# Kernel tuning notes

Hardware: AMD Instinct MI355X
Metric: run time of the kernel (lower is better)

## Reference

```python
"""Hybrid decoder trunk: 4 layers of an interleaved + parallel hybrid with Hymba-style meta tokens.

Even layers: RG-LRU (Griffin) and chunked gated linear attention (GLA) run as parallel head
groups behind one combined input projection and one output projection. Odd layers: multi-head
latent attention (DeepSeek-V3 MLA) with a decoupled rotary key. Every branch is gated
Mamba-block style by a SiLU path of its own width. Pre-RMSNorm, plain residual adds, final RMSNorm.

Inputs : x (BATCH, SEQ, D_MODEL) float32, positions (BATCH, SEQ) int32, learned parameters.
Output : (BATCH, SEQ, D_MODEL); the 16 prepended meta tokens are dropped.
"""
import jax, jax.numpy as jnp
from jax import lax
import numpy as np

D_MODEL = 1024
BATCH = 8
SEQ = 2048
DEPTH = 4

N_META = 16
EPS = 1e-6
RNN_WIDTH = D_MODEL
RNN_BLOCKS = 8
RNN_BLOCK = RNN_WIDTH // RNN_BLOCKS
CONV_WIDTH = 4
RGLRU_C = 8.0
GLA_HEADS = 4
GLA_DK = D_MODEL // 2 // GLA_HEADS
GLA_DV = D_MODEL // GLA_HEADS
GLA_GATE_RANK = 16
GLA_TAU = 16.0
GLA_CHUNK = 64
MLA_HEADS = 16
MLA_NOPE = 64
MLA_ROPE = 32
MLA_V = 64
MLA_Q_RANK = D_MODEL // 2
MLA_KV_RANK = D_MODEL // 4
ROPE_BASE = 10000.0
Q_BLOCK = 128

N_AB = (DEPTH + 1) // 2
N_C = DEPTH // 2

EVEN_SPLITS = (RNN_WIDTH, RNN_WIDTH, GLA_HEADS * GLA_DK, GLA_HEADS * GLA_DK,
               GLA_HEADS * GLA_DV, GLA_GATE_RANK, GLA_HEADS * GLA_DV)
EVEN_IN = sum(EVEN_SPLITS)
EVEN_MIX = RNN_WIDTH + GLA_HEADS * GLA_DV
ODD_SPLITS = (MLA_Q_RANK, MLA_KV_RANK, MLA_ROPE, MLA_HEADS * MLA_V)
ODD_IN = sum(ODD_SPLITS)
ODD_MIX = MLA_HEADS * MLA_V


def _split(t, sizes):
    idx = np.cumsum(sizes)[:-1].tolist()
    return jnp.split(t, idx, axis=-1)


def rmsnorm(x, g):
    xf = x.astype(jnp.float32)
    y = xf * lax.rsqrt(jnp.mean(xf * xf, axis=-1, keepdims=True) + EPS)
    return (y * g.astype(jnp.float32)).astype(x.dtype)


def apply_rope(x, cos, sin):
    xf = x.astype(jnp.float32)
    x1, x2 = jnp.split(xf, 2, axis=-1)
    return jnp.concatenate([x1 * cos - x2 * sin, x2 * cos + x1 * sin], axis=-1).astype(x.dtype)


def causal_conv(x, w, b):
    T = x.shape[1]
    xp = jnp.pad(x, ((0, 0), (CONV_WIDTH - 1, 0), (0, 0)))
    y = xp[:, 0:T] * w[0]
    for k in range(1, CONV_WIDTH):
        y = y + xp[:, k:k + T] * w[k]
    return y + b


def rglru(x, gate_a_w, gate_a_b, gate_x_w, gate_x_b, lam):
    B, T, _ = x.shape
    xf = x.astype(jnp.float32)
    xb = xf.reshape(B, T, RNN_BLOCKS, RNN_BLOCK)
    r = jax.nn.sigmoid(jnp.einsum('btgi,gij->btgj', xb, gate_a_w.astype(jnp.float32)).reshape(B, T, RNN_WIDTH)
                       + gate_a_b.astype(jnp.float32))
    i = jax.nn.sigmoid(jnp.einsum('btgi,gij->btgj', xb, gate_x_w.astype(jnp.float32)).reshape(B, T, RNN_WIDTH)
                       + gate_x_b.astype(jnp.float32))
    log_a = -RGLRU_C * r * jax.nn.softplus(-lam.astype(jnp.float32))
    a = jnp.exp(log_a)
    u = jnp.sqrt(-jnp.expm1(2.0 * log_a)) * (i * xf)

    def combine(e1, e2):
        a1, b1 = e1
        a2, b2 = e2
        return a1 * a2, a2 * b1 + b2

    _, h = lax.associative_scan(combine, (a, u), axis=1)
    return h.astype(x.dtype)


def gla_chunked(q, k, v, log_alpha):
    B, T, H, DK = q.shape
    DV = v.shape[-1]
    dtype = v.dtype
    pad = (-N_META) % GLA_CHUNK
    padf = lambda t: jnp.pad(t.astype(jnp.float32), ((0, 0), (pad, 0), (0, 0), (0, 0)))
    q, k, v, la = padf(q), padf(k), padf(v), padf(log_alpha)
    Tp = T + pad
    N = Tp // GLA_CHUNK

    def chunks(t):
        return t.reshape(B, N, GLA_CHUNK, H, t.shape[-1]).transpose(1, 0, 3, 2, 4)

    q, k, v, la = chunks(q), chunks(k), chunks(v), chunks(la)
    b = jnp.cumsum(la, axis=3)
    b_last = b[:, :, :, -1:, :]
    q_dec = q * jnp.exp(b)
    k_inv = k * jnp.exp(-b)
    k_end = k * jnp.exp(b_last - b)
    causal = jnp.tril(jnp.ones((GLA_CHUNK, GLA_CHUNK), dtype=bool))
    s = jnp.where(causal, jnp.einsum('nbhcd,nbhsd->nbhcs', q_dec, k_inv), 0.0)
    o_intra = jnp.einsum('nbhcs,nbhse->nbhce', s, v)

    def step(S, inp):
        qd, ke, vv, bl = inp
        o = jnp.einsum('bhcd,bhde->bhce', qd, S)
        S = jnp.exp(bl)[:, :, 0, :, None] * S + jnp.einsum('bhcd,bhce->bhde', ke, vv)
        return S, o

    S0 = jnp.zeros((B, H, DK, DV), jnp.float32)
    _, o_inter = lax.scan(step, S0, (q_dec, k_end, v, b_last))
    o = (o_intra + o_inter).transpose(1, 0, 3, 2, 4).reshape(B, Tp, H, DV)[:, pad:]
    return o.astype(dtype)


def ab_mixer(h, w_in, conv_w, conv_b, gate_a_w, gate_a_b, gate_x_w, gate_x_b, lam,
             alpha_w, alpha_b, gla_norm, w_out):
    B, T, _ = h.shape
    xa, ga, q, k, v, ad, gb = _split(h @ w_in, EVEN_SPLITS)
    ya = rglru(causal_conv(xa, conv_w, conv_b), gate_a_w, gate_a_b, gate_x_w, gate_x_b, lam)
    ya = ya * jax.nn.silu(ga)
    q = q.reshape(B, T, GLA_HEADS, GLA_DK) * (GLA_DK ** -0.5)
    k = k.reshape(B, T, GLA_HEADS, GLA_DK)
    v = v.reshape(B, T, GLA_HEADS, GLA_DV)
    log_alpha = jax.nn.log_sigmoid((ad @ alpha_w + alpha_b).astype(jnp.float32)) / GLA_TAU
    log_alpha = log_alpha.reshape(B, T, GLA_HEADS, GLA_DK)
    ob = rmsnorm(gla_chunked(q, k, v, log_alpha), gla_norm).reshape(B, T, GLA_HEADS * GLA_DV)
    ob = ob * jax.nn.silu(gb)
    return jnp.concatenate([ya, ob], axis=-1) @ w_out


def causal_mla_attention(q_nope, q_rope, k_nope, k_rope, v):
    T = q_nope.shape[1]
    Tp = -(-T // Q_BLOCK) * Q_BLOCK
    padt = lambda t: jnp.pad(t, ((0, 0), (0, Tp - T)) + ((0, 0),) * (t.ndim - 2))
    q_nope, q_rope, k_nope, k_rope, v = map(padt, (q_nope, q_rope, k_nope, k_rope, v))
    scale = (MLA_NOPE + MLA_ROPE) ** -0.5
    outs = []
    for n in range(Tp // Q_BLOCK):
        q0, q1 = n * Q_BLOCK, (n + 1) * Q_BLOCK
        s = (jnp.einsum('bqhd,bkhd->bhqk', q_nope[:, q0:q1], k_nope[:, :q1])
             + jnp.einsum('bqhr,bkr->bhqk', q_rope[:, q0:q1], k_rope[:, :q1]))
        s = s.astype(jnp.float32) * scale
        qi = jnp.arange(q0, q1)[:, None]
        ki = jnp.arange(q1)[None, :]
        s = jnp.where(ki <= qi, s, -jnp.inf)
        p = jax.nn.softmax(s, axis=-1).astype(v.dtype)
        outs.append(jnp.einsum('bhqk,bkhd->bqhd', p, v[:, :q1]))
    return jnp.concatenate(outs, axis=1)[:, :T]


def mla_mixer(h, w_in, q_norm, w_q_up, kv_norm, w_kv_up, w_out, cos, sin):
    B, T, _ = h.shape
    cq, ckv, k_rope, gate = _split(h @ w_in, ODD_SPLITS)
    q = (rmsnorm(cq, q_norm) @ w_q_up).reshape(B, T, MLA_HEADS, MLA_NOPE + MLA_ROPE)
    q_nope, q_rope = q[..., :MLA_NOPE], q[..., MLA_NOPE:]
    kv = (rmsnorm(ckv, kv_norm) @ w_kv_up).reshape(B, T, MLA_HEADS, MLA_NOPE + MLA_V)
    k_nope, v = kv[..., :MLA_NOPE], kv[..., MLA_NOPE:]
    q_rope = apply_rope(q_rope, cos[:, :, None, :], sin[:, :, None, :])
    k_rope = apply_rope(k_rope, cos, sin)
    o = causal_mla_attention(q_nope, q_rope, k_nope, k_rope, v).reshape(B, T, ODD_MIX)
    return (o * jax.nn.silu(gate)) @ w_out


def setup_inputs(seed: int = 0) -> dict:
    key = jax.random.key(seed)
    ks = iter(jax.random.split(key, 32))
    nrm = lambda shape, scale: jax.random.normal(next(ks), shape, jnp.float32) * scale
    u = jax.random.uniform(next(ks), (N_AB, RNN_WIDTH), jnp.float32, 0.9, 0.999)
    s = u ** (1.0 / RGLRU_C)
    lam = jnp.log(s) - jnp.log1p(-s)
    return {
        "x": nrm((BATCH, SEQ, D_MODEL), 1.0),
        "positions": jnp.broadcast_to(jnp.arange(SEQ, dtype=jnp.int32)[None], (BATCH, SEQ)),
        "meta_tokens": nrm((N_META, D_MODEL), 1.0),
        "ab_norm": 1.0 + nrm((N_AB, D_MODEL), 0.1),
        "ab_w_in": nrm((N_AB, D_MODEL, EVEN_IN), D_MODEL ** -0.5),
        "ab_conv_w": nrm((N_AB, CONV_WIDTH, RNN_WIDTH), CONV_WIDTH ** -0.5),
        "ab_conv_b": nrm((N_AB, RNN_WIDTH), 0.01),
        "ab_gate_a_w": nrm((N_AB, RNN_BLOCKS, RNN_BLOCK, RNN_BLOCK), RNN_BLOCK ** -0.5),
        "ab_gate_a_b": nrm((N_AB, RNN_WIDTH), 0.01),
        "ab_gate_x_w": nrm((N_AB, RNN_BLOCKS, RNN_BLOCK, RNN_BLOCK), RNN_BLOCK ** -0.5),
        "ab_gate_x_b": nrm((N_AB, RNN_WIDTH), 0.01),
        "ab_lru_lambda": lam,
        "ab_alpha_w": nrm((N_AB, GLA_GATE_RANK, GLA_HEADS * GLA_DK), GLA_GATE_RANK ** -0.5),
        "ab_alpha_b": nrm((N_AB, GLA_HEADS * GLA_DK), 0.1),
        "ab_gla_norm": 1.0 + nrm((N_AB, GLA_DV), 0.1),
        "ab_w_out": nrm((N_AB, EVEN_MIX, D_MODEL), EVEN_MIX ** -0.5),
        "c_norm": 1.0 + nrm((N_C, D_MODEL), 0.1),
        "c_w_in": nrm((N_C, D_MODEL, ODD_IN), D_MODEL ** -0.5),
        "c_q_norm": 1.0 + nrm((N_C, MLA_Q_RANK), 0.1),
        "c_w_q_up": nrm((N_C, MLA_Q_RANK, MLA_HEADS * (MLA_NOPE + MLA_ROPE)), MLA_Q_RANK ** -0.5),
        "c_kv_norm": 1.0 + nrm((N_C, MLA_KV_RANK), 0.1),
        "c_w_kv_up": nrm((N_C, MLA_KV_RANK, MLA_HEADS * (MLA_NOPE + MLA_V)), MLA_KV_RANK ** -0.5),
        "c_w_out": nrm((N_C, ODD_MIX, D_MODEL), ODD_MIX ** -0.5),
        "final_norm": 1.0 + nrm((D_MODEL,), 0.1),
    }


def reference(x, positions, meta_tokens, ab_norm, ab_w_in, ab_conv_w, ab_conv_b, ab_gate_a_w,
              ab_gate_a_b, ab_gate_x_w, ab_gate_x_b, ab_lru_lambda, ab_alpha_w, ab_alpha_b,
              ab_gla_norm, ab_w_out, c_norm, c_w_in, c_q_norm, c_w_q_up, c_kv_norm, c_w_kv_up,
              c_w_out, final_norm):
    B = x.shape[0]
    meta = jnp.broadcast_to(meta_tokens.astype(x.dtype)[None], (B, N_META, D_MODEL))
    h = jnp.concatenate([meta, x], axis=1)
    meta_pos = jnp.broadcast_to(jnp.arange(N_META, dtype=positions.dtype)[None], (B, N_META))
    pos = jnp.concatenate([meta_pos, positions + N_META], axis=1)
    inv_freq = ROPE_BASE ** (-jnp.arange(0, MLA_ROPE, 2, dtype=jnp.float32) / MLA_ROPE)
    ang = pos.astype(jnp.float32)[..., None] * inv_freq
    cos, sin = jnp.cos(ang), jnp.sin(ang)
    for layer in range(DEPTH):
        j = layer // 2
        if layer % 2 == 0:
            h = h + ab_mixer(rmsnorm(h, ab_norm[j]), ab_w_in[j], ab_conv_w[j], ab_conv_b[j],
                             ab_gate_a_w[j], ab_gate_a_b[j], ab_gate_x_w[j], ab_gate_x_b[j],
                             ab_lru_lambda[j], ab_alpha_w[j], ab_alpha_b[j], ab_gla_norm[j],
                             ab_w_out[j])
        else:
            h = h + mla_mixer(rmsnorm(h, c_norm[j]), c_w_in[j], c_q_norm[j], c_w_q_up[j],
                              c_kv_norm[j], c_w_kv_up[j], c_w_out[j], cos, sin)
    h = rmsnorm(h, final_norm)
    return h[:, N_META:]
```

## Files before the change

### kernel.hip

```cpp
#include <hip/hip_runtime.h>
#include <hip/hip_cooperative_groups.h>
#include <cstdio>
#include <cmath>
namespace cg = cooperative_groups;

typedef unsigned short bf16_t;
typedef short bf16x8 __attribute__((ext_vector_type(8)));
typedef float f32x4 __attribute__((ext_vector_type(4)));
typedef unsigned u32x4 __attribute__((ext_vector_type(4)));
typedef unsigned u32x2 __attribute__((ext_vector_type(2)));

constexpr int T_ = 2064;
constexpr int M_ = 8 * T_;
constexpr int TP_ = 2112;
constexpr float EPS_ = 1e-6f;
constexpr int SMEM_BYTES = 75776;
constexpr float QSCALE_MLA = 0.10206207261596575f * 1.4426950408889634f;

constexpr size_t W_PER_J = 11796480;
constexpr size_t W_IN_E = 0, W_OUT_E = 5373952, W_IN_O = 7471104, W_Q = 9437184, W_KV = 10223616, W_O = 10747904;

struct Params {
  const float* x; const int* positions; const float* meta;
  const float *ab_norm, *ab_w_in, *ab_conv_w, *ab_conv_b, *ab_gate_a_w, *ab_gate_a_b, *ab_gate_x_w, *ab_gate_x_b,
// ... 482 lines not shown
      issue(ra0, rb0, rx0);
      compute(0);
      store(ra1, rb1, rx1, 1);
      __syncthreads();
      issue(ra1, rb1, rx1);
      compute(1);
      c_kt += 2;
      if (c_kt == nk) { c_kt = 0; tile_end(); }
      store(ra0, rb0, rx0, 0);
      __syncthreads();
    }
  }
  __syncthreads();
}

__device__ __forceinline__ void gla_decay_unit(const Params& p, const WS& ws, int j, int u) {
  const int c = u % 33; const int bh = u / 33; const int hd = bh & 3, b = bh >> 2;
  bf16_t* Qs = (bf16_t*)smem;
  bf16_t* Ks = Qs + 64 * 136;
  float* ADs = (float*)(smem + 2 * 64 * 136 * 2);
  float* HT = ADs + 64 * 16;
  const int tid = opaque_tid();
  const int tbase = 64 * c - 48;
#pragma unroll
  for (int i = 0; i < 4; ++i) {
    const int ci = tid + 256 * i; const int row = ci >> 4, ch = ci & 15; const int t = tbase + row;
    u32x4 qv = (u32x4){0, 0, 0, 0}, kv = (u32x4){0, 0, 0, 0};
    if (t >= 0) {
      qv = *(const u32x4*)(ws.Q + (size_t)(b * T_ + t) * 512 + hd * 128 + ch * 8);
      kv = *(const u32x4*)(ws.K + (size_t)(b * T_ + t) * 512 + hd * 128 + ch * 8);
    }
    *(u32x4*)(Qs + row * 136 + ch * 8) = qv;
    *(u32x4*)(Ks + row * 136 + ch * 8) = kv;
    const int t2 = tbase + (ci >> 4);
    ADs[ci] = t2 >= 0 ? bf2f(ws.AD[(size_t)(b * T_ + t2) * 16 + (ci & 15)]) : 0.f;
  }
  const int d = tid & 127, half = tid >> 7;
  float aw[16];
#pragma unroll
  for (int r = 0; r < 16; ++r) aw[r] = p.ab_alpha_w[(size_t)(j * 16 + r) * 512 + hd * 128 + d];
  const float abias = p.ab_alpha_b[j * 512 + hd * 128 + d];
  __syncthreads();
  float cs[32];
  float run = 0.f;
#pragma unroll
  for (int ii = 0; ii < 32; ++ii) {
    const int row = half * 32 + ii;
    float xv = abias;
#pragma unroll
    for (int r4 = 0; r4 < 4; ++r4) {
      const float4 a4 = *(const float4*)(ADs + row * 16 + r4 * 4);
      xv += a4.x * aw[r4 * 4] + a4.y * aw[r4 * 4 + 1] + a4.z * aw[r4 * 4 + 2] + a4.w * aw[r4 * 4 + 3];
    }
    float la = (fminf(xv, 0.f) - __logf(1.f + __expf(-fabsf(xv)))) * 0.0625f;
    if (tbase + row < 0) la = 0.f;
    run += la;
    cs[ii] = run;
  }
  HT[half * 128 + d] = run;
  __syncthreads();
  const float off = half ? HT[d] : 0.f;
  const float blast = HT[d] + HT[128 + d];
#pragma unroll
  for (int ii = 0; ii < 32; ++ii) {
    const int row = half * 32 + ii;
    const float bb = cs[ii] + off;
    const float eb = __expf(bb), ebi = __expf(-bb);
    Qs[row * 136 + d] = f2bf(bf2f(Qs[row * 136 + d]) * eb);
    Ks[row * 136 + d] = f2bf(bf2f(Ks[row * 136 + d]) * ebi);
  }
  if (half == 0) ws.BL[(size_t)((b * 4 + hd) * 33 + c) * 128 + d] = __expf(blast);
  __syncthreads();
#pragma unroll
  for (int i = 0; i < 4; ++i) {
    const int ci = tid + 256 * i; const int row = ci >> 4, ch = ci & 15; const int t = tbase + row;
    if (t >= 0) {
      *(u32x4*)(ws.Q + (size_t)(b * T_ + t) * 512 + hd * 128 + ch * 8) = *(const u32x4*)(Qs + row * 136 + ch * 8);
      *(u32x4*)(ws.K + (size_t)(b * T_ + t) * 512 + hd * 128 + ch * 8) = *(const u32x4*)(Ks + row * 136 + ch * 8);
    }
  }
  __syncthreads();
}

__device__ __forceinline__ void gla_unit(const Params& p, const WS& ws, int u, bool dry = false) {
  const int sl = u & 7; const int bh = u >> 3; const int hd = bh & 3, b = bh >> 2;
  bf16_t* QDs = (bf16_t*)smem;
  bf16_t* KIs = QDs + 64 * 136;
  bf16_t* KIT = KIs + 64 * 136;
  bf16_t* VTs = KIT + 128 * 72;
  bf16_t* STs = VTs + 32 * 72;
  bf16_t* Ps = STs + 32 * 136;
  const int tid = opaque_tid(), lane = tid & 63, w = tid >> 6, lr = lane & 15, lq = lane >> 4;
  for (int i = tid; i < 32 * 136 / 2; i += 256) ((unsigned*)STs)[i] = 0u;
  f32x4 sacc[2][2];
#pragma unroll
  for (int a = 0; a < 2; ++a)
#pragma unroll
    for (int bb = 0; bb < 2; ++bb) sacc[a][bb] = (f32x4){0.f, 0.f, 0.f, 0.f};
  u32x4 qrA[4], krA[4], vrA, qrB[4], krB[4], vrB;
  float eblA[2], eblB[2];
  const float* BLp = ws.BL + (size_t)((b * 4 + hd) * 33) * 128;
  auto prefetch = [&](int c, u32x4 (&qr)[4], u32x4 (&kr)[4], u32x4& vr, float (&ebl)[2]) {
    const int tbase = 64 * c - 48;
#pragma unroll
    for (int i = 0; i < 4; ++i) {
      const int ci = tid + 256 * i; const int row = ci >> 4, ch = ci & 15; const int t = tbase + row;
      qr[i] = (u32x4){0, 0, 0, 0}; kr[i] = (u32x4){0, 0, 0, 0};
      if (t >= 0) {
        qr[i] = *(const u32x4*)(ws.Q + (size_t)(b * T_ + t) * 512 + hd * 128 + ch * 8);
        kr[i] = *(const u32x4*)(ws.K + (size_t)(b * T_ + t) * 512 + hd * 128 + ch * 8);
      }
    }
    {
      const int row = tid >> 2, ch = tid & 3; const int t = tbase + row;
      vr = (u32x4){0, 0, 0, 0};
      if (t >= 0) vr = *(const u32x4*)(ws.V + (size_t)(b * T_ + t) * 1024 + hd * 256 + sl * 32 + ch * 8);
    }
    ebl[0] = BLp[c * 128 + 16 * (2 * w) + lr];
    ebl[1] = BLp[c * 128 + 16 * (2 * w + 1) + lr];
  };
  prefetch(0, qrA, krA, vrA, eblA);
  prefetch(1, qrB, krB, vrB, eblB);
  auto body = [&](int c, u32x4 (&qr)[4], u32x4 (&kr)[4], u32x4& vr, float (&ebl)[2]) {
#pragma unroll
    for (int i = 0; i < 4; ++i) {
      const int ci = tid + 256 * i; const int row = ci >> 4, ch = ci & 15;
      *(u32x4*)(QDs + row * 136 + ch * 8) = qr[i];
      *(u32x4*)(KIs + row * 136 + ch * 8) = kr[i];
      const unsigned kk[4] = {kr[i].x, kr[i].y, kr[i].z, kr[i].w};
#pragma unroll
      for (int e = 0; e < 4; ++e) {
        KIT[(ch * 8 + 2 * e) * 72 + (row ^ ((ch & 7) << 3))] = (bf16_t)(kk[e] & 0xffffu);
        KIT[(ch * 8 + 2 * e + 1) * 72 + (row ^ ((ch & 7) << 3))] = (bf16_t)(kk[e] >> 16);
      }
    }
    {
      const int row = tid >> 2, ch = tid & 3;
      const unsigned vv[4] = {vr.x, vr.y, vr.z, vr.w};
#pragma unroll
      for (int e = 0; e < 4; ++e) {
        VTs[(ch * 8 + 2 * e) * 72 + (row ^ (ch << 3))] = (bf16_t)(vv[e] & 0xffffu);
        VTs[(ch * 8 + 2 * e + 1) * 72 + (row ^ (ch << 3))] = (bf16_t)(vv[e] >> 16);
      }
    }
    const float eb0 = ebl[0], eb1 = ebl[1];
    __syncthreads();
    if (c + 2 < 33) prefetch(c + 2, qr, kr, vr, ebl);
    bf16x8 xq[4];
#pragma unroll
    for (int ks = 0; ks < 4; ++ks) xq[ks] = *(const bf16x8*)(QDs + (16 * w + lr) * 136 + 32 * ks + 8 * lq);
    const int irow = 16 * w + lr;
#pragma unroll
    for (int mt = 0; mt < 4; ++mt) {
      u32x2 pk = (u32x2){0u, 0u};
      if (mt <= w) {
        f32x4 a = (f32x4){0.f, 0.f, 0.f, 0.f};
#pragma unroll
        for (int ks = 0; ks < 4; ++ks) {
          const bf16x8 kf = *(const bf16x8*)(KIs + (16 * mt + lr) * 136 + 32 * ks + 8 * lq);
          a = MFMA16(kf, xq[ks], a);
        }
        const int ip = 16 * mt + 4 * lq;
        const float v0 = (ip + 0 <= irow) ? a[0] : 0.f, v1 = (ip + 1 <= irow) ? a[1] : 0.f;
        const float v2 = (ip + 2 <= irow) ? a[2] : 0.f, v3 = (ip + 3 <= irow) ? a[3] : 0.f;
        pk.x = cvt_pk_bf16(v0, v1); pk.y = cvt_pk_bf16(v2, v3);
      }
      *(u32x2*)(Ps + irow * 72 + 16 * mt + 4 * lq) = pk;
    }
    __syncthreads();
    f32x4 oacc[2];
    oacc[0] = (f32x4){0.f, 0.f, 0.f, 0.f}; oacc[1] = (f32x4){0.f, 0.f, 0.f, 0.f};
#pragma unroll
    for (int ks = 0; ks < 2; ++ks) {
      if (2 * ks <= w) {
        const bf16x8 pb = *(const bf16x8*)(Ps + irow * 72 + 32 * ks + 8 * lq);
#pragma unroll
        for (int mt = 0; mt < 2; ++mt) {
          const bf16x8 vf = *(const bf16x8*)(VTs + (16 * mt + lr) * 72 + (((4 * ks + lq) ^ (((16 * mt + lr) >> 3) & 3)) << 3));
          oacc[mt] = MFMA16(vf, pb, oacc[mt]);
        }
      }
    }
#pragma unroll
    for (int ks = 0; ks < 4; ++ks)
#pragma unroll
      for (int mt = 0; mt < 2; ++mt) {
        const bf16x8 sf = *(const bf16x8*)(STs + (16 * mt + lr) * 136 + 32 * ks + 8 * lq);
        oacc[mt] = MFMA16(sf, xq[ks], oacc[mt]);
      }
    {
      const int t = 64 * c - 48 + irow;
      float sq = 0.f;
#pragma unroll
      for (int mt = 0; mt < 2; ++mt) sq += oacc[mt][0] * oacc[mt][0] + oacc[mt][1] * oacc[mt][1] + oacc[mt][2] * oacc[mt][2] + oacc[mt][3] * oacc[mt][3];
      sq += __shfl_xor(sq, 16); sq += __shfl_xor(sq, 32);
      if (t >= 0 && !dry) {
        const size_t row = (size_t)(b * T_ + t);
#pragma unroll
        for (int mt = 0; mt < 2; ++mt) {
          u32x2 pk; pk.x = cvt_pk_bf16(oacc[mt][0], oacc[mt][1]); pk.y = cvt_pk_bf16(oacc[mt][2], oacc[mt][3]);
          *(u32x2*)(ws.V + row * 1024 + hd * 256 + sl * 32 + 16 * mt + 4 * lq) = pk;
        }
        if (lq == 0) ws.SSQ[row * 32 + hd * 8 + sl] = sq;
      }
    }
    __syncthreads();
#pragma unroll
    for (int ntl = 0; ntl < 2; ++ntl) {
#pragma unroll
      for (int ks = 0; ks < 2; ++ks) {
        const bf16x8 kf = *(const bf16x8*)(KIT + (16 * (2 * w + ntl) + lr) * 72 + (((4 * ks + lq) ^ (((16 * (2 * w + ntl) + lr) >> 3) & 7)) << 3));
#pragma unroll
        for (int mt = 0; mt < 2; ++mt) {
          const bf16x8 vf = *(const bf16x8*)(VTs + (16 * mt + lr) * 72 + (((4 * ks + lq) ^ (((16 * mt + lr) >> 3) & 3)) << 3));
          sacc[mt][ntl] = MFMA16(vf, kf, sacc[mt][ntl]);
        }
      }
      const float e = ntl ? eb1 : eb0;
#pragma unroll
      for (int mt = 0; mt < 2; ++mt) {
        sacc[mt][ntl] = scale4(sacc[mt][ntl], e);
#pragma unroll
        for (int jj = 0; jj < 4; ++jj) STs[(16 * mt + 4 * lq + jj) * 136 + 16 * (2 * w + ntl) + lr] = f2bf(sacc[mt][ntl][jj]);
      }
    }
    __syncthreads();
  };
#pragma unroll 1
  for (int c = 0; c < 33; c += 2) {
    body(c, qrA, krA, vrA, eblA);
    if (c + 1 < 33) body(c + 1, qrB, krB, vrB, eblB);
  }
}

__device__ __forceinline__ void rglru_unit(const Params& p, const WS& ws, int j, int u, bool dry = false) {
  const int jq = u & 3, g = (u >> 2) & 7, b = u >> 5;
  bf16_t* XC = (bf16_t*)smem;
  bf16_t* WG = XC + 64 * 136;
  float* AUa = (float*)(smem + 34816);
  float* AUu = AUa + 64 * 33;
  float* SEGA = AUu + 64 * 33;
  float* SEGH = SEGA + 256;
  float* CARRY = SEGH + 256;
  const int tid = opaque_tid(), lane = tid & 63, w = tid >> 6, lr = lane & 15, lq = lane >> 4;
#pragma unroll 4
  for (int i = 0; i < 32; ++i) {
    const int e = tid + 256 * i;
    const int gate = e >> 12, k = (e >> 5) & 127, n = e & 31;
    const float* gw = gate ? p.ab_gate_x_w : p.ab_gate_a_w;
    WG[(gate * 32 + n) * 136 + k] = f2bf(gw[((size_t)(j * 8 + g) * 128 + k) * 128 + 32 * jq + n]);
  }
  if (tid < 32) CARRY[tid] = 0.f;
  const int cc = tid & 15, rb = 4 * (tid >> 4);
  float cw[4][8], cb[8];
#pragma unroll
  for (int e = 0; e < 8; ++e) {
    cb[e] = p.ab_conv_b[j * 1024 + 128 * g + 8 * cc + e];
#pragma unroll
    for (int k = 0; k < 4; ++k) cw[k][e] = p.ab_conv_w[(size_t)(j * 4 + k) * 1024 + 128 * g + 8 * cc + e];
  }
  float ba[2][4], bx[2][4], sp[2][4];
#pragma unroll
  for (int mt = 0; mt < 2; ++mt)
#pragma unroll
    for (int jj = 0; jj < 4; ++jj) {
      const int ch = j * 1024 + 128 * g + 32 * jq + 16 * mt + 4 * lq + jj;
      ba[mt][jj] = p.ab_gate_a_b[ch]; bx[mt][jj] = p.ab_gate_x_b[ch];
      sp[mt][jj] = 8.f * log1pf(__expf(-p.ab_lam[ch]));
    }
  const int sc = tid & 31, ssg = tid >> 5;
  u32x4 xinA[7], xinB[7];
  bf16_t gavA[8], gavB[8];
  auto prefetch = [&](int tile, u32x4 (&xin)[7], bf16_t (&gav)[8]) {
    const int t0 = 64 * tile;
#pragma unroll
    for (int m = 0; m < 7; ++m) {
      const int tt = t0 + rb - 3 + m;
      xin[m] = (u32x4){0, 0, 0, 0};
      if (tt >= 0 && tt < T_) xin[m] = *(const u32x4*)(ws.XA + (size_t)(b * T_ + tt) * 1024 + 128 * g + 8 * cc);
    }
#pragma unroll
    for (int i = 0; i < 8; ++i) {
      const int t = t0 + 8 * ssg + i;
      gav[i] = 0;
      if (t < T_) gav[i] = ws.GA[(size_t)(b * T_ + t) * 1024 + 128 * g + 32 * jq + sc];
    }
  };
  prefetch(0, xinA, gavA);
  prefetch(1, xinB, gavB);
  __syncthreads();
  auto body = [&](int tile, u32x4 (&xin)[7], bf16_t (&gav)[8]) {
    const int t0 = 64 * tile;
#pragma unroll
    for (int r = 0; r < 4; ++r) {
      float y[8];
#pragma unroll
      for (int e = 0; e < 8; ++e) y[e] = cb[e];
#pragma unroll
      for (int k = 0; k < 4; ++k) {
        const u32x4 xv = xin[r + k];
        y[0] += cw[k][0] * bflo(xv.x); y[1] += cw[k][1] * bfhi(xv.x);
        y[2] += cw[k][2] * bflo(xv.y); y[3] += cw[k][3] * bfhi(xv.y);
        y[4] += cw[k][4] * bflo(xv.z); y[5] += cw[k][5] * bfhi(xv.z);
        y[6] += cw[k][6] * bflo(xv.w); y[7] += cw[k][7] * bfhi(xv.w);
      }
      u32x4 pk; pk.x = cvt_pk_bf16(y[0], y[1]); pk.y = cvt_pk_bf16(y[2], y[3]); pk.z = cvt_pk_bf16(y[4], y[5]); pk.w = cvt_pk_bf16(y[6], y[7]);
      *(u32x4*)(XC + (rb + r) * 136 + 8 * cc) = pk;
    }
    float gcur[8];
#pragma unroll
    for (int i = 0; i < 8; ++i) gcur[i] = bf2f(gav[i]);
    __syncthreads();
    if (tile + 2 < 33) prefetch(tile + 2, xin, gav);
    {
      f32x4 ga_[2][2];
#pragma unroll
      for (int a = 0; a < 2; ++a)
#pragma unroll
        for (int bb = 0; bb < 2; ++bb) ga_[a][bb] = (f32x4){0.f, 0.f, 0.f, 0.f};
#pragma unroll
      for (int ks = 0; ks < 4; ++ks) {
        const bf16x8 xf = *(const bf16x8*)(XC + (16 * w + lr) * 136 + 32 * ks + 8 * lq);
#pragma unroll
        for (int gate = 0; gate < 2; ++gate)
#pragma unroll
          for (int mt = 0; mt < 2; ++mt) {
            const bf16x8 wf = *(const bf16x8*)(WG + (gate * 32 + 16 * mt + lr) * 136 + 32 * ks + 8 * lq);
            ga_[gate][mt] = MFMA16(wf, xf, ga_[gate][mt]);
          }
      }
      const int tok = 16 * w + lr;
#pragma unroll
      for (int mt = 0; mt < 2; ++mt)
#pragma unroll
        for (int jj = 0; jj < 4; ++jj) {
          const int n = 16 * mt + 4 * lq + jj;
          const float xcv = bf2f(XC[tok * 136 + 32 * jq + n]);
          const float r = sigmoidf_(ga_[0][mt][jj] + ba[mt][jj]);
          const float ig = sigmoidf_(ga_[1][mt][jj] + bx[mt][jj]);
          const float la = -r * sp[mt][jj];
          const float a = __expf(la);
          const float x2 = 2.f * la;
          const float om = x2 > -0.02f ? -x2 * (1.f + 0.5f * x2 * (1.f + x2 * (1.f / 3.f))) : 1.f - a * a;
          const float mult = __builtin_amdgcn_sqrtf(fmaxf(om, 0.f));
          AUa[tok * 33 + n] = a;
          AUu[tok * 33 + n] = mult * ig * xcv;
        }
    }
    __syncthreads();
    {
      float A = 1.f, Hh = 0.f;
#pragma unroll
      for (int i = 0; i < 8; ++i) {
        const float a = AUa[(8 * ssg + i) * 33 + sc], uu = AUu[(8 * ssg + i) * 33 + sc];
        Hh = a * Hh + uu; A *= a;
      }
      SEGA[ssg * 32 + sc] = A; SEGH[ssg * 32 + sc] = Hh;
    }
    __syncthreads();
    float hin = CARRY[sc];
#pragma unroll
    for (int s2 = 0; s2 < 7; ++s2)
      if (s2 < ssg) hin = SEGA[s2 * 32 + sc] * hin + SEGH[s2 * 32 + sc];
    __syncthreads();
    {
      float h = hin;
#pragma unroll
      for (int i = 0; i < 8; ++i) {
        const float a = AUa[(8 * ssg + i) * 33 + sc], uu = AUu[(8 * ssg + i) * 33 + sc];
        h = a * h + uu;
        const int t = t0 + 8 * ssg + i;
        if (t < T_ && !dry) ws.GA[(size_t)(b * T_ + t) * 1024 + 128 * g + 32 * jq + sc] = f2bf(h * siluf_(gcur[i]));
      }
      if (ssg == 7) CARRY[sc] = h;
    }
  };
#pragma unroll 1
  for (int tile = 0; tile < 33; tile += 2) {
    body(tile, xinA, gavA);
    if (tile + 1 < 33) body(tile + 1, xinB, gavB);
  }
  __syncthreads();
}

__device__ __forceinline__ void phase_gla_norm(const Params& p, const WS& ws, int j) {
  const size_t gtid = (size_t)opaque_bid() * 256 + opaque_tid(), gsz = (size_t)gridDim.x * 256;
  const float* gn = p.ab_gla_norm + j * 256;
#pragma unroll 4
  for (size_t idx = gtid; idx < (size_t)M_ * 128; idx += gsz) {
    const size_t row = idx >> 7; const int c8 = (int)(idx & 127); const int hd = c8 >> 5; const int dv = (c8 & 31) * 8;
    const float4 s0 = *(const float4*)(ws.SSQ + row * 32 + hd * 8), s1 = *(const float4*)(ws.SSQ + row * 32 + hd * 8 + 4);
    const float ssum = (s0.x + s0.y + s0.z + s0.w) + (s1.x + s1.y + s1.z + s1.w);
    const float rstd = rsqrtf(ssum * (1.f / 256.f) + EPS_);
    const u32x4 ov = *(const u32x4*)(ws.V + row * 1024 + c8 * 8);
    const u32x4 gv = *(const u32x4*)(ws.GB + row * 1024 + c8 * 8);
    const float4 g0 = *(const float4*)(gn + dv), g1 = *(const float4*)(gn + dv + 4);
    float o[8] = {bflo(ov.x), bfhi(ov.x), bflo(ov.y), bfhi(ov.y), bflo(ov.z), bfhi(ov.z), bflo(ov.w), bfhi(ov.w)};
    const float gg[8] = {bflo(gv.x), bfhi(gv.x), bflo(gv.y), bfhi(gv.y), bflo(gv.z), bfhi(gv.z), bflo(gv.w), bfhi(gv.w)};
    const float nn[8] = {g0.x, g0.y, g0.z, g0.w, g1.x, g1.y, g1.z, g1.w};
#pragma unroll
    for (int e = 0; e < 8; ++e) o[e] = o[e] * rstd * nn[e] * siluf_(gg[e]);
    u32x4 pk; pk.x = cvt_pk_bf16(o[0], o[1]); pk.y = cvt_pk_bf16(o[2], o[3]); pk.z = cvt_pk_bf16(o[4], o[5]); pk.w = cvt_pk_bf16(o[6], o[7]);
    *(u32x4*)(ws.V + row * 1024 + c8 * 8) = pk;
  }
}

__device__ __forceinline__ void attn_unit(const WS& ws, int u, bool dry = false) {
  const int qb = 16 - (u >> 7); const int bh = u & 127; const int hd = bh & 15, b = bh >> 4;
  bf16_t* Kt = (bf16_t*)smem;
  bf16_t* Vl = Kt + 2 * 64 * 104;
  const int tid = opaque_tid(), lane = tid & 63, w = tid >> 6, lr = lane & 15, lq = lane >> 4;
  const int q0 = 128 * qb;
  int nkt = 2 * qb + 2; if (nkt > 33) nkt = 33;
  bf16x8 xq[2][3];
  int qi[2];
#pragma unroll
  for (int nt = 0; nt < 2; ++nt) {
    qi[nt] = q0 + 32 * w + 16 * nt + lr;
    const int qc = qi[nt] < T_ ? qi[nt] : T_ - 1;
#pragma unroll
    for (int ks = 0; ks < 2; ++ks)
      xq[nt][ks] = *(const bf16x8*)(ws.QB + (size_t)(b * T_ + qc) * 1536 + hd * 96 + 32 * ks + 8 * lq);
    {
      const u32x4 raw = *(const u32x4*)(ws.QB + (size_t)(b * T_ + qc) * 1536 + hd * 96 + 64 + 8 * lq);
      u32x4 oth;
      oth.x = __shfl_xor(raw.x, 32); oth.y = __shfl_xor(raw.y, 32); oth.z = __shfl_xor(raw.z, 32); oth.w = __shfl_xor(raw.w, 32);
      const float sgn = lq < 2 ? -1.f : 1.f;
      const float2* rp = ws.ROPE + (size_t)(b * T_ + qc) * 16 + 8 * (lq & 1);
      const unsigned rw[4] = {raw.x, raw.y, raw.z, raw.w}, ow[4] = {oth.x, oth.y, oth.z, oth.w};
      unsigned res[4];
#pragma unroll
      for (int e = 0; e < 4; ++e) {
        const float2 c0 = rp[2 * e], c1 = rp[2 * e + 1];
        const float r0 = bflo(rw[e]) * c0.x + sgn * bflo(ow[e]) * c0.y;
        const float r1 = bfhi(rw[e]) * c1.x + sgn * bfhi(ow[e]) * c1.y;
        res[e] = cvt_pk_bf16(r0, r1);
      }
      xq[nt][2] = as_bf16x8((u32x4){res[0], res[1], res[2], res[3]});
    }
  }
  float mrun[2] = {-INFINITY, -INFINITY}, lsum[2] = {0.f, 0.f};
  f32x4 oacc[4][2];
#pragma unroll
  for (int a = 0; a < 4; ++a)
#pragma unroll
    for (int bb = 0; bb < 2; ++bb) oacc[a][bb] = (f32x4){0.f, 0.f, 0.f, 0.f};
  u32x4 kregA[3], vregA[2], kregB[3], vregB[2];
  const bf16_t* vbase = ws.VT + ((size_t)(b * 16 + hd) * 64) * TP_;
  auto loadg = [&](int kt, u32x4 (&kreg)[3], u32x4 (&vreg)[2]) {
#pragma unroll
    for (int i = 0; i < 3; ++i) {
      const int ci = tid + 256 * i; const int key = ci / 12, ch = ci - key * 12;
      int gk = 64 * kt + key; if (gk > T_ - 1) gk = T_ - 1;
      const bf16_t* src = ch < 8 ? ws.KN + (size_t)(b * T_ + gk) * 1024 + hd * 64 + ch * 8
                                 : ws.KR + (size_t)(b * T_ + gk) * 32 + (ch - 8) * 8;
      kreg[i] = *(const u32x4*)src;
    }
#pragma unroll
    for (int i = 0; i < 2; ++i) {
      const int ci = tid + 256 * i; const int dv = ci >> 3, ch = ci & 7;
      vreg[i] = *(const u32x4*)(vbase + (size_t)dv * TP_ + 64 * kt + ch * 8);
      if (64 * kt + ch * 8 >= T_) vreg[i] = (u32x4){0u, 0u, 0u, 0u};
    }
  };
// ... 82 lines not shown
      }
    stores(buf ^ 1, kregn, vregn);
    __syncthreads();
  };
#pragma unroll 1
  for (int kt = 0; kt < nkt2; kt += 2) {
    body(kt, 0, kregA, vregA, kregB, vregB);
    body(kt + 1, 1, kregB, vregB, kregA, vregA);
  }
#pragma unroll
  for (int nt = 0; nt < 2; ++nt) {
    float l = lsum[nt];
    l += __shfl_xor(l, 16); l += __shfl_xor(l, 32);
    const float inv = 1.f / l;
    if (qi[nt] < T_) {
      const size_t row = (size_t)(b * T_ + qi[nt]);
#pragma unroll
      for (int mt = 0; mt < 4; ++mt) {
        const u32x2 gv = *(const u32x2*)(ws.GATE + row * 1024 + hd * 64 + 16 * mt + 4 * lq);
        const float o0 = oacc[mt][nt][0] * inv * siluf_(bflo(gv.x)), o1 = oacc[mt][nt][1] * inv * siluf_(bfhi(gv.x));
        const float o2 = oacc[mt][nt][2] * inv * siluf_(bflo(gv.y)), o3 = oacc[mt][nt][3] * inv * siluf_(bfhi(gv.y));
        u32x2 pk; pk.x = cvt_pk_bf16(o0, o1); pk.y = cvt_pk_bf16(o2, o3);
        if (!dry) *(u32x2*)(ws.QB + row * 1536 + hd * 96 + 16 * mt + 4 * lq) = pk;
      }
    }
  }
}

__device__ __forceinline__ void phase_final(const Params& p, const WS& ws) {
  const int tidf = opaque_tid();
  const int lane = tidf & 63;
  const int gw = opaque_bid() * 4 + (tidf >> 6), nw = gridDim.x * 4;
#pragma unroll 2
  for (int r = gw; r < 8 * 2048; r += nw) {
    const int b = r >> 11, s = r & 2047;
    const size_t hoff = (size_t)(b * T_ + 16 + s) * 1024;
    float4 v[4];
    float ssum = 0.f;
#pragma unroll
    for (int i = 0; i < 4; ++i) {
      const u32x2 hi = *(const u32x2*)(ws.HHI + hoff + i * 256 + lane * 4), lo = *(const u32x2*)(ws.HLO + hoff + i * 256 + lane * 4);
      v[i] = make_float4(bflo(hi.x) + bflo(lo.x), bfhi(hi.x) + bfhi(lo.x), bflo(hi.y) + bflo(lo.y), bfhi(hi.y) + bfhi(lo.y));
      ssum += v[i].x * v[i].x + v[i].y * v[i].y + v[i].z * v[i].z + v[i].w * v[i].w;
    }
#pragma unroll
    for (int o = 1; o < 64; o <<= 1) ssum += __shfl_xor(ssum, o);
    const float rstd = rsqrtf(ssum * (1.f / 1024.f) + EPS_);
#pragma unroll
    for (int i = 0; i < 4; ++i) {
      const float4 g = *(const float4*)(p.final_norm + i * 256 + lane * 4);
      float4 o; o.x = v[i].x * rstd * g.x; o.y = v[i].y * rstd * g.y; o.z = v[i].z * rstd * g.z; o.w = v[i].w * rstd * g.w;
      *(float4*)(p.out + (size_t)r * 1024 + i * 256 + lane * 4) = o;
    }
  }
}

__global__ void __launch_bounds__(256, 2) fwd_megakernel(Params p) {
  cg::grid_group grid = cg::this_grid();
  if (p.inv_freq[0] < 0.f) grid.sync();
  volatile LAS unsigned* xst = (volatile LAS unsigned*)(smem + SMEM_BYTES);
  if (threadIdx.x == 0) { xst[0] = 0u; xst[1] = 0u; xst[2] = 0u; xst[3] = 0u; }
  __syncthreads();
  const XcdBarrier xb = xcd_barrier_post((unsigned*)(p.ws + BAR_OFF), xst);
  {
    const WS ws = make_ws(p);
    phase_prologue(p, ws);
  }
  xcd_barrier(xb);
#pragma unroll 1
  for (int layer = 0; layer < 4; ++layer) {
    const int j = layer >> 1;
    if ((layer & 1) == 0) {
      {
        const WS ws = make_ws(p);
        const bf16_t* wb = ws.W + (size_t)j * W_PER_J;
#pragma unroll 1
        for (int rep = 0; rep < REP_GEMM; ++rep)
          gemm_stream<true, EPI_E1, 4>(ws, ws.HHI, nullptr, 1024, 1 << 30, 64, wb + W_IN_E, 1024, 1.f / 1024.f, 41, 129 * 41, xcd_bid(opaque_bid()), false);
      }
      xcd_barrier(xb);
      {
        const WS ws = make_ws(p);
#pragma unroll 1
        for (int u = opaque_bid(); u < 8 * 4 * 33; u += gridDim.x) gla_decay_unit(p, ws, j, u);
      }
      xcd_barrier(xb);
      {
#pragma unroll 1
        for (int rep = 0; rep < REP_E2; ++rep)
#pragma unroll 1
        for (int u = opaque_bid(); u < 512; u += gridDim.x) {
          if (u >= 256) { const WS ws = make_ws(p); rglru_unit(p, ws, j, u - 256, rep < REP_E2 - 1); }
          else { const WS ws = make_ws(p); gla_unit(p, ws, u, rep < REP_E2 - 1); }
        }
      }
      xcd_barrier(xb);
      {
        const WS ws = make_ws(p);
        phase_gla_norm(p, ws, j);
      }
      xcd_barrier(xb);
      {
        const WS ws = make_ws(p);
        const bf16_t* wb = ws.W + (size_t)j * W_PER_J;
#pragma unroll 1
        for (int rep = 0; rep < REP_GEMM; ++rep)
          gemm_stream<false, EPI_RES, 5>(ws, ws.GA, ws.V, 1024, 16, 64, wb + W_OUT_E, 2048, 0.f, 8, 128 * 8, xcd_bid(opaque_bid()), rep < REP_GEMM - 1);
      }
      xcd_barrier(xb);
    } else {
      {
        const WS ws = make_ws(p);
        const bf16_t* wb = ws.W + (size_t)j * W_PER_J;
#pragma unroll 1
        for (int rep = 0; rep < REP_GEMM; ++rep)
          gemm_stream<true, EPI_O1, 4>(ws, ws.HHI, nullptr, 1024, 1 << 30, 64, wb + W_IN_O, 1024, 1.f / 1024.f, 15, 129 * 15, xcd_bid(opaque_bid()), false);
      }
      xcd_barrier(xb);
      {
        const WS ws = make_ws(p);
        const bf16_t* wb = ws.W + (size_t)j * W_PER_J;
#pragma unroll 1
        for (int rep = 0; rep < REP_GEMM; ++rep) {
          gemm_stream<true, EPI_Q, 4>(ws, ws.CQ, nullptr, 512, 1 << 30, 64, wb + W_Q, 512, 1.f / 512.f, 12, 129 * 12, xcd_bid(opaque_bid()), false);
          gemm_stream<true, EPI_KV, 4>(ws, ws.CKV, nullptr, 256, 1 << 30, 64, wb + W_KV, 256, 1.f / 256.f, 16, 129 * 16, xcd_bid((opaque_bid() + (int)(gridDim.x >> 1)) % (int)gridDim.x), false);
        }
      }
      xcd_barrier(xb);
      {
        const WS ws = make_ws(p);
#pragma unroll 1
        for (int rep = 0; rep < REP_ATTN; ++rep)
#pragma unroll 1
        for (int r = 0, b0 = opaque_bid(); r * (int)gridDim.x < 17 * 128; ++r) {
          const int u = r * (int)gridDim.x + ((r & 1) ? (int)gridDim.x - 1 - b0 : b0);
          if (u < 17 * 128) attn_unit(ws, u, rep < REP_ATTN - 1);
          __syncthreads();
        }
      }
      xcd_barrier(xb);
      {
        const WS ws = make_ws(p);
        const bf16_t* wb = ws.W + (size_t)j * W_PER_J;
#pragma unroll 1
        for (int rep = 0; rep < REP_GEMM; ++rep)
          gemm_stream<false, EPI_RES, 5>(ws, ws.QB, nullptr, 1536, 1 << 30, 96, wb + W_O, 1024, 0.f, 8, 128 * 8, xcd_bid(opaque_bid()), rep < REP_GEMM - 1);
      }
      xcd_barrier(xb);
    }
  }
  {
    const WS ws = make_ws(p);
    phase_final(p, ws);
  }
}

extern "C" void kernel_launch(void* const* d_in, const int* in_sizes, int n_in, void* d_out, int out_size, void* d_ws,
                              size_t ws_size, hipStream_t stream) {
  static int grid_blocks = 0;
  if (!grid_blocks) {
    int dev = 0, cus = 0, per_cu = 0;
    hipGetDevice(&dev);
    hipDeviceGetAttribute(&cus, hipDeviceAttributeMultiprocessorCount, dev);
    hipOccupancyMaxActiveBlocksPerMultiprocessor(&per_cu, fwd_megakernel, 256, 0);
    if (per_cu < 1) per_cu = 1;
    if (per_cu > 2) per_cu = 2;
    grid_blocks = cus * per_cu;
// ... 19 lines not shown
```

Baseline: 2.542 ms.

## Hoist RG-LRU causal conv into decay phase and defer output stores

Moves the RG-LRU causal depthwise convolution out of the scan kernel into a separate conv_unit, which runs in place over XA during the GLA decay phase as 64 extra work units. The scan then just copies preconvolved tiles into shared memory, needing fewer prefetch registers (4 vectors instead of 7 per buffer). Both the GLA and RG-LRU units now hold their per-chunk output stores in registers and issue them after the next chunk's barrier, so the global writes overlap later compute. This adds an extra full read/write pass over XA and more live registers for the pending outputs.

```diff
diff --git a/kernel.hip b/kernel.hip
--- a/kernel.hip
+++ b/kernel.hip
@@ -588,6 +588,57 @@
   __syncthreads();
 }
 
+__device__ __forceinline__ void conv_unit(const Params& p, const WS& ws, int j, int u) {
+  const int g = u & 7, b = u >> 3;
+  const int tid = opaque_tid();
+  const int c8 = tid & 15, seg = tid >> 4;
+  const int t0 = seg * 129;
+  const int cbase = 128 * g + 8 * c8;
+  float cw[4][8], cb[8];
+#pragma unroll
+  for (int e = 0; e < 8; ++e) {
+    cb[e] = p.ab_conv_b[j * 1024 + cbase + e];
+#pragma unroll
+    for (int k = 0; k < 4; ++k) cw[k][e] = p.ab_conv_w[(size_t)(j * 4 + k) * 1024 + cbase + e];
+  }
+  bf16_t* xp = ws.XA + (size_t)(b * T_) * 1024 + cbase;
+  float x0[8], x1[8], x2[8];
+  {
+    u32x4 h[3];
+#pragma unroll
+    for (int m = 0; m < 3; ++m) {
+      const int t = t0 - 3 + m;
+      h[m] = (u32x4){0, 0, 0, 0};
+      if (t >= 0) h[m] = *(const u32x4*)(xp + (size_t)t * 1024);
+    }
+    const u32x4 a = h[0], bq = h[1], c = h[2];
+    x0[0] = bflo(a.x); x0[1] = bfhi(a.x); x0[2] = bflo(a.y); x0[3] = bfhi(a.y); x0[4] = bflo(a.z); x0[5] = bfhi(a.z); x0[6] = bflo(a.w); x0[7] = bfhi(a.w);
+    x1[0] = bflo(bq.x); x1[1] = bfhi(bq.x); x1[2] = bflo(bq.y); x1[3] = bfhi(bq.y); x1[4] = bflo(bq.z); x1[5] = bfhi(bq.z); x1[6] = bflo(bq.w); x1[7] = bfhi(bq.w);
+    x2[0] = bflo(c.x); x2[1] = bfhi(c.x); x2[2] = bflo(c.y); x2[3] = bfhi(c.y); x2[4] = bflo(c.z); x2[5] = bfhi(c.z); x2[6] = bflo(c.w); x2[7] = bfhi(c.w);
+  }
+  __syncthreads();
+#pragma unroll 1
+  for (int tt = 0; tt < 129; tt += 3) {
+    u32x4 r[3];
+#pragma unroll
+    for (int m = 0; m < 3; ++m) r[m] = *(const u32x4*)(xp + (size_t)(t0 + tt + m) * 1024);
+#pragma unroll
+    for (int m = 0; m < 3; ++m) {
+      float x3[8];
+      x3[0] = bflo(r[m].x); x3[1] = bfhi(r[m].x); x3[2] = bflo(r[m].y); x3[3] = bfhi(r[m].y);
+      x3[4] = bflo(r[m].z); x3[5] = bfhi(r[m].z); x3[6] = bflo(r[m].w); x3[7] = bfhi(r[m].w);
+      float y[8];
+#pragma unroll
+      for (int e = 0; e < 8; ++e) y[e] = cb[e] + cw[0][e] * x0[e] + cw[1][e] * x1[e] + cw[2][e] * x2[e] + cw[3][e] * x3[e];
+      u32x4 pk; pk.x = cvt_pk_bf16(y[0], y[1]); pk.y = cvt_pk_bf16(y[2], y[3]); pk.z = cvt_pk_bf16(y[4], y[5]); pk.w = cvt_pk_bf16(y[6], y[7]);
+      *(u32x4*)(xp + (size_t)(t0 + tt + m) * 1024) = pk;
+#pragma unroll
+      for (int e = 0; e < 8; ++e) { x0[e] = x1[e]; x1[e] = x2[e]; x2[e] = x3[e]; }
+    }
+  }
+  __syncthreads();
+}
+
 __device__ __forceinline__ void gla_unit(const Params& p, const WS& ws, int u, bool dry = false) {
   const int sl = u & 7; const int bh = u >> 3; const int hd = bh & 3, b = bh >> 2;
   bf16_t* QDs = (bf16_t*)smem;
@@ -627,6 +678,16 @@
   };
   prefetch(0, qrA, krA, vrA, eblA);
   prefetch(1, qrB, krB, vrB, eblB);
+  u32x2 opend[2]; float sqpend = 0.f; int tpend = -1;
+  opend[0] = (u32x2){0u, 0u}; opend[1] = (u32x2){0u, 0u};
+  auto flush_o = [&]() {
+    if (tpend >= 0 && !dry) {
+      const size_t row = (size_t)(b * T_ + tpend);
+#pragma unroll
+      for (int mt = 0; mt < 2; ++mt) *(u32x2*)(ws.V + row * 1024 + hd * 256 + sl * 32 + 16 * mt + 4 * lq) = opend[mt];
+      if (lq == 0) ws.SSQ[row * 32 + hd * 8 + sl] = sqpend;
+    }
+  };
   auto body = [&](int c, u32x4 (&qr)[4], u32x4 (&kr)[4], u32x4& vr, float (&ebl)[2]) {
 #pragma unroll
     for (int i = 0; i < 4; ++i) {
@@ -651,6 +712,7 @@
     }
     const float eb0 = ebl[0], eb1 = ebl[1];
     __syncthreads();
+    flush_o();
     if (c + 2 < 33) prefetch(c + 2, qr, kr, vr, ebl);
     bf16x8 xq[4];
 #pragma unroll
@@ -700,15 +762,10 @@
 #pragma unroll
       for (int mt = 0; mt < 2; ++mt) sq += oacc[mt][0] * oacc[mt][0] + oacc[mt][1] * oacc[mt][1] + oacc[mt][2] * oacc[mt][2] + oacc[mt][3] * oacc[mt][3];
       sq += __shfl_xor(sq, 16); sq += __shfl_xor(sq, 32);
-      if (t >= 0 && !dry) {
-        const size_t row = (size_t)(b * T_ + t);
-#pragma unroll
-        for (int mt = 0; mt < 2; ++mt) {
-          u32x2 pk; pk.x = cvt_pk_bf16(oacc[mt][0], oacc[mt][1]); pk.y = cvt_pk_bf16(oacc[mt][2], oacc[mt][3]);
-          *(u32x2*)(ws.V + row * 1024 + hd * 256 + sl * 32 + 16 * mt + 4 * lq) = pk;
-        }
-        if (lq == 0) ws.SSQ[row * 32 + hd * 8 + sl] = sq;
-      }
+      tpend = t;
+      sqpend = sq;
+#pragma unroll
+      for (int mt = 0; mt < 2; ++mt) { opend[mt].x = cvt_pk_bf16(oacc[mt][0], oacc[mt][1]); opend[mt].y = cvt_pk_bf16(oacc[mt][2], oacc[mt][3]); }
     }
     __syncthreads();
 #pragma unroll
@@ -737,6 +794,7 @@
     body(c, qrA, krA, vrA, eblA);
     if (c + 1 < 33) body(c + 1, qrB, krB, vrB, eblB);
   }
+  flush_o();
 }
 
 __device__ __forceinline__ void rglru_unit(const Params& p, const WS& ws, int j, int u, bool dry = false) {
@@ -757,14 +815,6 @@
     WG[(gate * 32 + n) * 136 + k] = f2bf(gw[((size_t)(j * 8 + g) * 128 + k) * 128 + 32 * jq + n]);
   }
   if (tid < 32) CARRY[tid] = 0.f;
-  const int cc = tid & 15, rb = 4 * (tid >> 4);
-  float cw[4][8], cb[8];
-#pragma unroll
-  for (int e = 0; e < 8; ++e) {
-    cb[e] = p.ab_conv_b[j * 1024 + 128 * g + 8 * cc + e];
-#pragma unroll
-    for (int k = 0; k < 4; ++k) cw[k][e] = p.ab_conv_w[(size_t)(j * 4 + k) * 1024 + 128 * g + 8 * cc + e];
-  }
   float ba[2][4], bx[2][4], sp[2][4];
 #pragma unroll
   for (int mt = 0; mt < 2; ++mt)
@@ -775,15 +825,15 @@
       sp[mt][jj] = 8.f * log1pf(__expf(-p.ab_lam[ch]));
     }
   const int sc = tid & 31, ssg = tid >> 5;
-  u32x4 xinA[7], xinB[7];
+  u32x4 xinA[4], xinB[4];
   bf16_t gavA[8], gavB[8];
-  auto prefetch = [&](int tile, u32x4 (&xin)[7], bf16_t (&gav)[8]) {
+  auto prefetch = [&](int tile, u32x4 (&xin)[4], bf16_t (&gav)[8]) {
     const int t0 = 64 * tile;
 #pragma unroll
-    for (int m = 0; m < 7; ++m) {
-      const int tt = t0 + rb - 3 + m;
-      xin[m] = (u32x4){0, 0, 0, 0};
-      if (tt >= 0 && tt < T_) xin[m] = *(const u32x4*)(ws.XA + (size_t)(b * T_ + tt) * 1024 + 128 * g + 8 * cc);
+    for (int i = 0; i < 4; ++i) {
+      const int ci = tid + 256 * i; const int row = ci >> 4, ch = ci & 15; const int t = t0 + row;
+      xin[i] = (u32x4){0, 0, 0, 0};
+      if (t < T_) xin[i] = *(const u32x4*)(ws.XA + (size_t)(b * T_ + t) * 1024 + 128 * g + 8 * ch);
     }
 #pragma unroll
     for (int i = 0; i < 8; ++i) {
@@ -795,28 +845,29 @@
   prefetch(0, xinA, gavA);
   prefetch(1, xinB, gavB);
   __syncthreads();
-  auto body = [&](int tile, u32x4 (&xin)[7], bf16_t (&gav)[8]) {
+  bf16_t ypend[8];
+  int ypend_t0 = -1;
+  auto flush_y = [&]() {
+    if (ypend_t0 >= 0) {
+#pragma unroll
+      for (int i = 0; i < 8; ++i) {
+        const int t = ypend_t0 + 8 * ssg + i;
+        if (t < T_ && !dry) ws.GA[(size_t)(b * T_ + t) * 1024 + 128 * g + 32 * jq + sc] = ypend[i];
+      }
+    }
+  };
+  auto body = [&](int tile, u32x4 (&xin)[4], bf16_t (&gav)[8]) {
     const int t0 = 64 * tile;
 #pragma unroll
-    for (int r = 0; r < 4; ++r) {
-      float y[8];
-#pragma unroll
-      for (int e = 0; e < 8; ++e) y[e] = cb[e];
-#pragma unroll
-      for (int k = 0; k < 4; ++k) {
-        const u32x4 xv = xin[r + k];
-        y[0] += cw[k][0] * bflo(xv.x); y[1] += cw[k][1] * bfhi(xv.x);
-        y[2] += cw[k][2] * bflo(xv.y); y[3] += cw[k][3] * bfhi(xv.y);
-        y[4] += cw[k][4] * bflo(xv.z); y[5] += cw[k][5] * bfhi(xv.z);
-        y[6] += cw[k][6] * bflo(xv.w); y[7] += cw[k][7] * bfhi(xv.w);
-      }
-      u32x4 pk; pk.x = cvt_pk_bf16(y[0], y[1]); pk.y = cvt_pk_bf16(y[2], y[3]); pk.z = cvt_pk_bf16(y[4], y[5]); pk.w = cvt_pk_bf16(y[6], y[7]);
-      *(u32x4*)(XC + (rb + r) * 136 + 8 * cc) = pk;
+    for (int i = 0; i < 4; ++i) {
+      const int ci = tid + 256 * i; const int row = ci >> 4, ch = ci & 15;
+      *(u32x4*)(XC + row * 136 + 8 * ch) = xin[i];
     }
     float gcur[8];
 #pragma unroll
     for (int i = 0; i < 8; ++i) gcur[i] = bf2f(gav[i]);
     __syncthreads();
+    flush_y();
     if (tile + 2 < 33) prefetch(tile + 2, xin, gav);
     {
       f32x4 ga_[2][2];
@@ -876,9 +927,10 @@
         const float a = AUa[(8 * ssg + i) * 33 + sc], uu = AUu[(8 * ssg + i) * 33 + sc];
         h = a * h + uu;
         const int t = t0 + 8 * ssg + i;
-        if (t < T_ && !dry) ws.GA[(size_t)(b * T_ + t) * 1024 + 128 * g + 32 * jq + sc] = f2bf(h * siluf_(gcur[i]));
+        ypend[i] = f2bf(h * siluf_(gcur[i]));
       }
       if (ssg == 7) CARRY[sc] = h;
+      ypend_t0 = t0;
     }
   };
 #pragma unroll 1
@@ -886,6 +938,7 @@
     body(tile, xinA, gavA);
     if (tile + 1 < 33) body(tile + 1, xinB, gavB);
   }
+  flush_y();
   __syncthreads();
 }
 
@@ -1134,7 +1187,9 @@
       {
         const WS ws = make_ws(p);
 #pragma unroll 1
-        for (int u = opaque_bid(); u < 8 * 4 * 33; u += gridDim.x) gla_decay_unit(p, ws, j, u);
+        for (int u = opaque_bid(); u < 8 * 4 * 33 + 64; u += gridDim.x) {
+          if (u < 64) conv_unit(p, ws, j, u); else gla_decay_unit(p, ws, j, u - 64);
+        }
       }
       xcd_barrier(xb);
       {
```

New measurement: 2.527 ms. About the same (-0.6%).
